# Optimization experiments

Measured on AMD Instinct MI355X. Metric: run time of the kernel, lower is better.

The kernel has to match this reference:

```python
"""Hybrid bidirectional encoder trunk with parallel head groups (Hymba-style), run for two request batches.

Each layer:
  h = RMSNorm(x)
  p = h @ W_in  (one combined projection whose columns are partitioned among three mixers)
    mixer A (short gated conv, D/4 channels):   gB * conv3_centred(gC * xA)
    mixer B (differential attention, D/2 width): (softmax(q1 k1^T) - lambda softmax(q2 k2^T)) v, sub-RMSNorm, *(1-lambda_init)
    mixer C (chunked spatial-gating MLP, D/4):   u * (W_s RMSNorm(v) + b) within 128-token chunks, per head group
  x = x + concat(A, B, C) @ W_out
  x = x + relu(RMSNorm(x) @ W_up)^2 @ W_down
Inputs:  x_prompt (BATCH, SEQ, D_MODEL), x_sample (DEC_BATCH, DEC_SEQ, D_MODEL), per-layer weights stacked on a leading DEPTH axis.
Outputs: (y_prompt (BATCH, SEQ, D_MODEL), y_sample (DEC_BATCH, DEC_SEQ, D_MODEL)).
"""
import math
import jax, jax.numpy as jnp
from jax import lax

D_MODEL = 2048
BATCH = 2
SEQ = 4096
DEPTH = 2
DEC_BATCH = 2
DEC_SEQ = 16384

CONV_CH = D_MODEL // 4
CONV_WIDTH = 3
ATT_HD = 64
ATT_VD = 2 * ATT_HD
ATT_WIDTH = D_MODEL // 2
ATT_HEADS = ATT_WIDTH // ATT_VD
ATT_QK = ATT_HEADS * 2 * ATT_HD
ROT_DIM = ATT_HD // 4
ROPE_THETA = 500000.0
Q_BLOCK = 128
MLP_WIDTH = D_MODEL // 4
CHUNK = 128
MLP_HD = 128
MLP_HEADS = MLP_WIDTH // MLP_HD
D_FF = 4 * D_MODEL
EPS = 1e-6
SPLIT_SIZES = (CONV_CH, CONV_CH, CONV_CH, ATT_QK, ATT_QK, ATT_WIDTH, MLP_WIDTH, MLP_WIDTH)
IN_WIDTH = 3 * CONV_CH + 2 * ATT_QK + ATT_WIDTH + 2 * MLP_WIDTH
MIX_WIDTH = CONV_CH + ATT_WIDTH + MLP_WIDTH


def rms_norm(x, g):
    xf = x.astype(jnp.float32)
    y = xf * lax.rsqrt(jnp.mean(xf * xf, axis=-1, keepdims=True) + EPS)
    return (y * g.astype(jnp.float32)).astype(x.dtype)


def rope_tables(s):
    inv = ROPE_THETA ** (-jnp.arange(0, ROT_DIM, 2, dtype=jnp.float32) / ROT_DIM)
    ang = jnp.arange(s, dtype=jnp.float32)[:, None] * inv[None, :]
    return jnp.cos(ang), jnp.sin(ang)


def apply_partial_rope(x, cos, sin):
    half = ROT_DIM // 2
    xf = x.astype(jnp.float32)
    x1 = xf[..., :half]
    x2 = xf[..., half:ROT_DIM]
    c = cos[None, :, None, None, :]
    s = sin[None, :, None, None, :]
    out = jnp.concatenate([x1 * c - x2 * s, x2 * c + x1 * s, xf[..., ROT_DIM:]], axis=-1)
    return out.astype(x.dtype)


def short_conv_mixer(xa, gb, gc, w_conv):
    z = gc * xa
    zp = jnp.pad(z, ((0, 0), (1, 1), (0, 0)))
    conv = w_conv[0] * zp[:, :-2] + w_conv[1] * zp[:, 1:-1] + w_conv[2] * zp[:, 2:]
    return gb * conv


def diff_attention(q, k, v, lam, g_subln, lambda_init):
    b, s = q.shape[0], q.shape[1]
    nb = s // Q_BLOCK
    qb = q.reshape(b, nb, Q_BLOCK, ATT_HEADS, 2, ATT_HD).swapaxes(0, 1)
    scale = ATT_HD ** -0.5

    def block(qblk):
        sc = jnp.einsum('bqhcd,bkhcd->bhcqk', qblk, k).astype(jnp.float32) * scale
        p = jax.nn.softmax(sc, axis=-1)
        a = p[:, :, 0] - lam * p[:, :, 1]
        return jnp.einsum('bhqk,bkhe->bqhe', a.astype(v.dtype), v)

    o = lax.map(block, qb)
    o = o.swapaxes(0, 1).reshape(b, s, ATT_HEADS, ATT_VD)
    o = rms_norm(o, g_subln) * (1.0 - lambda_init)
    return o.reshape(b, s, ATT_WIDTH)


def chunk_spatial_gating(u, v, w_s, b_s, g_v):
    b, s, _ = u.shape
    n = s // CHUNK
    vn = rms_norm(v.reshape(b, n, CHUNK, MLP_HEADS, MLP_HD), g_v)
    mixed = jnp.einsum('hqp,bnphd->bnqhd', w_s, vn) + b_s.T[None, None, :, :, None]
    return u * mixed.reshape(b, s, MLP_WIDTH)


def encoder_layer(x, l, cos, sin, norm1_g, w_in, conv_w, q_norm_g, k_norm_g,
                  lam_q1, lam_k1, lam_q2, lam_k2, subln_g, sgu_norm_g, sgu_w, sgu_b,
                  w_out, norm2_g, w_up, w_down):
    b, s, _ = x.shape
    h = rms_norm(x, norm1_g[l])
    proj = h @ w_in[l]
    points = []
    acc = 0
    for sz in SPLIT_SIZES[:-1]:
        acc += sz
        points.append(acc)
    a_x, a_b, a_c, q, k, v, c_u, c_v = jnp.split(proj, points, axis=-1)

    out_a = short_conv_mixer(a_x, a_b, a_c, conv_w[l])

    q = q.reshape(b, s, ATT_HEADS, 2, ATT_HD)
    k = k.reshape(b, s, ATT_HEADS, 2, ATT_HD)
    v = v.reshape(b, s, ATT_HEADS, ATT_VD)
    q = apply_partial_rope(rms_norm(q, q_norm_g[l]), cos, sin)
    k = apply_partial_rope(rms_norm(k, k_norm_g[l]), cos, sin)
    lambda_init = 0.8 - 0.6 * math.exp(-0.3 * l)
    lam = (jnp.exp(jnp.sum(lam_q1[l].astype(jnp.float32) * lam_k1[l].astype(jnp.float32)))
           - jnp.exp(jnp.sum(lam_q2[l].astype(jnp.float32) * lam_k2[l].astype(jnp.float32)))
           + lambda_init)
    out_b = diff_attention(q, k, v, lam, subln_g[l], lambda_init)

    out_c = chunk_spatial_gating(jax.nn.gelu(c_u), jax.nn.gelu(c_v), sgu_w[l], sgu_b[l], sgu_norm_g[l])

    mixed = jnp.concatenate([out_a, out_b, out_c], axis=-1)
    x = x + mixed @ w_out[l]

    h2 = rms_norm(x, norm2_g[l])
    x = x + jnp.square(jax.nn.relu(h2 @ w_up[l])) @ w_down[l]
    return x


def run_trunk(x, norm1_g, w_in, conv_w, q_norm_g, k_norm_g, lam_q1, lam_k1, lam_q2, lam_k2,
              subln_g, sgu_norm_g, sgu_w, sgu_b, w_out, norm2_g, w_up, w_down):
    cos, sin = rope_tables(x.shape[1])
    for l in range(DEPTH):
        x = encoder_layer(x, l, cos, sin, norm1_g, w_in, conv_w, q_norm_g, k_norm_g,
                          lam_q1, lam_k1, lam_q2, lam_k2, subln_g, sgu_norm_g, sgu_w, sgu_b,
                          w_out, norm2_g, w_up, w_down)
    return x


def setup_inputs(seed: int = 0) -> dict:
    key = jax.random.key(seed)
    ks = jax.random.split(key, 20)
    f32 = jnp.float32

    def nrm(k, shape, scale):
        return jax.random.normal(k, shape, f32) * scale

    def gain(k, shape):
        return 1.0 + 0.02 * jax.random.normal(k, shape, f32)

    return {
        "x_prompt": nrm(ks[0], (BATCH, SEQ, D_MODEL), 1.0),
        "x_sample": nrm(ks[1], (DEC_BATCH, DEC_SEQ, D_MODEL), 1.0),
        "norm1_g": gain(ks[2], (DEPTH, D_MODEL)),
        "w_in": nrm(ks[3], (DEPTH, D_MODEL, IN_WIDTH), D_MODEL ** -0.5),
        "conv_w": nrm(ks[4], (DEPTH, CONV_WIDTH, CONV_CH), CONV_WIDTH ** -0.5),
        "q_norm_g": gain(ks[5], (DEPTH, ATT_HD)),
        "k_norm_g": gain(ks[6], (DEPTH, ATT_HD)),
        "lam_q1": nrm(ks[7], (DEPTH, ATT_HD), 0.1),
        "lam_k1": nrm(ks[8], (DEPTH, ATT_HD), 0.1),
        "lam_q2": nrm(ks[9], (DEPTH, ATT_HD), 0.1),
        "lam_k2": nrm(ks[10], (DEPTH, ATT_HD), 0.1),
        "subln_g": gain(ks[11], (DEPTH, ATT_VD)),
        "sgu_norm_g": gain(ks[12], (DEPTH, MLP_HD)),
        "sgu_w": nrm(ks[13], (DEPTH, MLP_HEADS, CHUNK, CHUNK), CHUNK ** -0.5),
        "sgu_b": 1.0 + nrm(ks[14], (DEPTH, MLP_HEADS, CHUNK), 0.01),
        "w_out": nrm(ks[15], (DEPTH, MIX_WIDTH, D_MODEL), MIX_WIDTH ** -0.5),
        "norm2_g": gain(ks[16], (DEPTH, D_MODEL)),
        "w_up": nrm(ks[17], (DEPTH, D_MODEL, D_FF), D_MODEL ** -0.5),
        "w_down": nrm(ks[18], (DEPTH, D_FF, D_MODEL), D_FF ** -0.5),
    }


def reference(x_prompt, x_sample, norm1_g, w_in, conv_w, q_norm_g, k_norm_g, lam_q1, lam_k1,
              lam_q2, lam_k2, subln_g, sgu_norm_g, sgu_w, sgu_b, w_out, norm2_g, w_up, w_down):
    y_prompt = run_trunk(x_prompt, norm1_g, w_in, conv_w, q_norm_g, k_norm_g, lam_q1, lam_k1,
                         lam_q2, lam_k2, subln_g, sgu_norm_g, sgu_w, sgu_b, w_out, norm2_g,
                         w_up, w_down)
    y_sample = run_trunk(x_sample, norm1_g, w_in, conv_w, q_norm_g, k_norm_g, lam_q1, lam_k1,
                         lam_q2, lam_k2, subln_g, sgu_norm_g, sgu_w, sgu_b, w_out, norm2_g,
                         w_up, w_down)
    return (y_prompt, y_sample)
```

## Files before the change

kernel.hip:

```cpp
#include <hip/hip_runtime.h>
#include <hip/hip_cooperative_groups.h>
#include <hip/hip_bf16.h>
#include <cstdio>
#include <cstdint>
namespace cg = cooperative_groups;
namespace pg8 {
#define PG8_LAS __attribute__((address_space(3)))
typedef unsigned short bf16_t;
typedef short bf16x8 __attribute__((ext_vector_type(8)));
typedef float f32x4 __attribute__((ext_vector_type(4)));
typedef unsigned u32x4 __attribute__((ext_vector_type(4)));
constexpr int BM = 256, BK = 64, HALF = 128, HTB = HALF * BK * 2  , STAGE_BYTES = 8 * HTB, NXCD = 8, WGM = 8;

__host__ __device__ __forceinline__ int lds_byte(int r, int c) { const int st = (r >> 4) * 2 + (c >> 5), rr = r & 15, cc = c & 31, ob = rr * 64 + cc * 2; return st * 1024 + (ob ^ (((ob >> 9) & 1) << 5)); }
__host__ __device__ __forceinline__ void stage_rc(int b, int& R, int& C) { const int st = b / 1024, sb = b % 1024, swz = sb ^ (((sb >> 9) & 1) << 5); R = (st >> 1) * 16 + swz / 64; C = (st & 1) * 32 + (swz % 64) / 2; }
__host__ __device__ __forceinline__ int perm32(int rho) { const int n = rho >> 4, i = rho & 15; return 8 * (i >> 2) + 4 * n + (i & 3); }

struct Unit { int pm, pn; };
struct Gemm { const bf16_t* A; const bf16_t* Bt; int M, N, K; };

struct StaticOrder {
    int nM, nN, nwg, G, c;
    __host__ __device__ void init(int M, int N, int G_, int c_) { nM = M / BM; nN = N / BM; nwg = nM * nN; G = G_; c = c_; }
    __host__ __device__ bool next(int i, Unit& u) const {
// ... 85 lines not shown
    const char* cA = (const char*)g.A + (size_t)cur.pm * tstep; const char* cB = (const char*)g.Bt + (size_t)cur.pn * tstep;
    S.a_ready(cur);
    if constexpr (SP2) {
        PG8_STAGE(PG8_SB(0, 0), cB, voffB); PG8_STAGE(PG8_SB(0, 1), cB + hstep, voffB); PG8_STAGE(PG8_SA(0, 0), cA, voffA); PG8_STAGE(PG8_SA(0, 1), cA + hstep, voffA);
        if (wr == 1) PG8_BAR;
        PG8_WAIT_V(2); PG8_BAR;
        PG8_STAGE(PG8_SB(1, 0), cB + kstep, voffB); PG8_STAGE(PG8_SA(1, 0), cA + kstep, voffA); PG8_STAGE(PG8_SB(1, 1), cB + hstep + kstep, voffB);
        PG8_WAIT_V(6); PG8_BAR;
    } else {
        PG8_STAGE(PG8_SB(0, 0), cB, voffB); PG8_STAGE(PG8_SA(0, 0), cA, voffA); PG8_STAGE(PG8_SB(0, 1), cB + hstep, voffB); PG8_STAGE(PG8_SA(0, 1), cA + hstep, voffA);
        if (wr == 1) PG8_BAR;
        PG8_WAIT_V(4); PG8_BAR;
        PG8_STAGE(PG8_SB(1, 0), cB + kstep, voffB); PG8_STAGE(PG8_SA(1, 0), cA + kstep, voffA); PG8_STAGE(PG8_SB(1, 1), cB + hstep + kstep, voffB);
        PG8_WAIT_V(6); PG8_BAR;
    }
    for (;;) {
        const bool has_next = S.next(ui + 1, nxt);
        const char* nA = has_next ? (const char*)g.A + (size_t)nxt.pm * tstep : cA; const char* nB = has_next ? (const char*)g.Bt + (size_t)nxt.pn * tstep : cB;
        for (int t = 0; t < nt; t += 2) {
            const bool last = (t == nt - 2);
            const char* a1 = cA + (size_t)(t + 1) * kstep;
            const char* a2 = last ? nA : cA + (size_t)(t + 2) * kstep; const char* b2 = last ? nB : cB + (size_t)(t + 2) * kstep;
            const char* a3 = a2 + kstep; const char* b3 = b2 + kstep;
            if (last && has_next) S.a_ready(nxt);
            if constexpr (SP2) {
            PG8_LDB(B0, 0, 0); PG8_LDB(B1, 0, 1); PG8_SCHED; PG8_LDA(At, 0, 0); PG8_STAGE(PG8_SA(1, 1), a1 + hstep, voffA);
            PG8_WAIT_V(8); PG8_WAIT_L(0); PG8_BAR; PG8_MMA(0, 0, At, B0); PG8_MMA(0, 1, At, B1); PG8_BAR; PG8_SCHED;
            PG8_LDA(At, 0, 1); PG8_STAGE(PG8_SB(0, 0), b2, voffB); PG8_STAGE(PG8_SB(0, 1), b2 + hstep, voffB); PG8_STAGE(PG8_SA(0, 0), a2, voffA);
            PG8_WAIT_V(8); PG8_WAIT_L(0); PG8_BAR; PG8_MMA(1, 0, At, B0); PG8_MMA(1, 1, At, B1); PG8_BAR; PG8_SCHED;
            PG8_LDB(B0, 1, 0); PG8_LDB(B1, 1, 1); PG8_SCHED; PG8_LDA(At, 1, 0); PG8_STAGE(PG8_SA(0, 1), a2 + hstep, voffA);
            PG8_WAIT_V(8); PG8_WAIT_L(0); PG8_BAR; PG8_MMA(0, 0, At, B0); PG8_MMA(0, 1, At, B1); PG8_BAR; PG8_SCHED;
            PG8_LDA(At, 1, 1); PG8_STAGE(PG8_SB(1, 0), b3, voffB); PG8_STAGE(PG8_SB(1, 1), b3 + hstep, voffB); PG8_STAGE(PG8_SA(1, 0), a3, voffA);
            PG8_WAIT_V(8); PG8_WAIT_L(0); PG8_BAR; PG8_MMA(1, 0, At, B0); PG8_MMA(1, 1, At, B1); PG8_BAR; PG8_SCHED;
            } else {
            PG8_LDB(B0, 0, 0); PG8_SCHED; PG8_LDA(At, 0, 0); PG8_STAGE(PG8_SA(1, 1), a1 + hstep, voffA);
            PG8_WAIT_L(8); PG8_BAR; PG8_WAIT_L(0); PG8_MMA(0, 0, At, B0); PG8_BAR; PG8_SCHED;
            PG8_LDB(B1, 0, 1); PG8_STAGE(PG8_SB(0, 0), b2, voffB);
            PG8_BAR; PG8_WAIT_L(0); PG8_MMA(0, 1, At, B1); PG8_BAR;
            PG8_LDA(At, 0, 1); PG8_STAGE(PG8_SA(0, 0), a2, voffA);
            PG8_BAR; PG8_WAIT_L(0); PG8_MMA(1, 0, At, B0); PG8_BAR; PG8_SCHED;
            PG8_STAGE(PG8_SB(0, 1), b2 + hstep, voffB);
            PG8_WAIT_V(6); PG8_BAR; PG8_MMA(1, 1, At, B1); PG8_BAR;
            PG8_LDB(B0, 1, 0); PG8_SCHED; PG8_LDA(At, 1, 0); PG8_STAGE(PG8_SA(0, 1), a2 + hstep, voffA);
            PG8_WAIT_L(8); PG8_BAR; PG8_WAIT_L(0); PG8_MMA(0, 0, At, B0); PG8_BAR; PG8_SCHED;
            PG8_LDB(B1, 1, 1); PG8_STAGE(PG8_SB(1, 0), b3, voffB);
            PG8_BAR; PG8_WAIT_L(0); PG8_MMA(0, 1, At, B1); PG8_BAR;
            PG8_LDA(At, 1, 1); PG8_STAGE(PG8_SA(1, 0), a3, voffA);
            PG8_BAR; PG8_WAIT_L(0); PG8_MMA(1, 0, At, B0); PG8_BAR; PG8_SCHED;
            PG8_STAGE(PG8_SB(1, 1), b3 + hstep, voffB);
            PG8_WAIT_V(6); PG8_BAR; PG8_MMA(1, 1, At, B1); PG8_BAR;
            }
        }
        if constexpr (ALIGN_EPI) { if (wr == 0) PG8_BAR; }
        if constexpr (!Epi::AFTER_DRAIN) { E(acc, cur, wr, wc, fr, fq); S.done(cur); }
        if (!has_next) break;
#pragma unroll
        for (int a = 0; a < 2; ++a)
#pragma unroll
            for (int b = 0; b < 2; ++b)
#pragma unroll
                for (int m = 0; m < 4; ++m)
#pragma unroll
                    for (int n = 0; n < 2; ++n) acc[a][b][m][n] = (f32x4){0.f, 0.f, 0.f, 0.f};
        cur = nxt; cA = nA; cB = nB; ++ui;
        if constexpr (ALIGN_EPI) { if (wr == 1) PG8_BAR; }
    }
    PG8_WAIT_V(0);
    if constexpr (!ALIGN_EPI) { if (wr == 0) PG8_BAR; }
    PG8_BAR;
    if constexpr (Epi::AFTER_DRAIN) { E.fused(acc, cur, wr, wc, fr, fq, lds, wid, lane); S.done(cur); }
#undef PG8_SA
#undef PG8_SB
#undef PG8_STAGE
#undef PG8_LDA
#undef PG8_LDB
#undef PG8_MMA
#undef PG8_WAIT_V
#undef PG8_WAIT_L
#undef PG8_BAR
#undef PG8_SCHED
}
}

#ifndef PHM
#define PHM 127
#endif
#ifndef MK_SINGLE
#define MK_SINGLE 1
#endif
constexpr int DM = 2048, MP = 8192, M_ALL = 40960, SEQ_P = 4096, SEQ_S = 16384, INW = 5632, DFF = 8192, NLAYER = 2;
constexpr int OFF_AX = 0, OFF_AB = 512, OFF_AC = 1024, OFF_Q = 1536, OFF_K = 2560, OFF_V = 3584, OFF_CU = 4608, OFF_CV = 5120;
constexpr int MIX_A = 0, MIX_B = 512, MIX_C = 1536;
constexpr float EPS = 1e-6f;
constexpr float C2 = 0.18033688011112042f;
constexpr size_t MiB = 1u << 20;
constexpr size_t WS_WT = 1 * MiB, WT_LAYER = 94 * MiB, WT_IN = 0, WT_OUT = 22 * MiB, WT_UP = 30 * MiB, WT_DN = 62 * MiB;
constexpr size_t WS_XN = 190 * MiB, WS_H = 352 * MiB, WS_PROJ = 352 * MiB, WS_MIX = 792 * MiB, WS_END = 992 * MiB;
static_assert(WS_WT + 2 * WT_LAYER <= WS_XN && WS_XN + (size_t)M_ALL * DM * 2 <= WS_H && WS_PROJ + (size_t)M_ALL * INW * 2 <= WS_MIX && WS_MIX + (size_t)M_ALL * DM * 2 <= WS_END && WS_H + (size_t)M_ALL * DFF * 2 <= WS_END, "ws map");
constexpr int NWAVES = 8, LDS_BYTES = 147456;

typedef unsigned short bf16;
typedef unsigned v4u __attribute__((ext_vector_type(4)));
typedef unsigned v2u __attribute__((ext_vector_type(2)));
typedef float f32x4 __attribute__((ext_vector_type(4)));
#define DI __device__ __forceinline__

DI unsigned pk2(float lo, float hi) { return pg8::cvt_pk_bf16(lo, hi); }
DI float bflo(unsigned u) { return __uint_as_float(u << 16); }
DI float bfhi(unsigned u) { return __uint_as_float(u & 0xffff0000u); }
DI float wave_sum(float v) {
#pragma unroll
    for (int o = 1; o < 64; o <<= 1) v += __shfl_xor(v, o);
    return v;
}
DI float wave_max(float v) {
#pragma unroll
    for (int o = 1; o < 64; o <<= 1) v = fmaxf(v, __shfl_xor(v, o));
    return v;
}
DI float gelu_tanh(float x) {
    const float z = x * (0.7978845608028654f + 0.035677408136300125f * x * x);
    const float e = __builtin_amdgcn_exp2f(-2.8853900817779268f * z);
    return x * __builtin_amdgcn_rcpf(1.0f + e);
}

DI void transpose_item(const float* W, int K, int N, bf16* WT, float* scr, int item, int lane) {
    const int nblk = N / 32, kb = item / nblk, nb = item % nblk, k0 = 64 * kb, n0 = 32 * nb;
#pragma unroll 8
    for (int i = 0; i < 32; ++i) { const int kk = 2 * i + (lane >> 5); scr[kk * 33 + (lane & 31)] = W[(size_t)(k0 + kk) * N + n0 + (lane & 31)]; }
    asm volatile("s_waitcnt lgkmcnt(0)" ::: "memory");
    const int c = lane & 7;
#pragma unroll
    for (int j = 0; j < 4; ++j) { const int n = (lane >> 3) + 8 * j; const float* s = scr + (8 * c) * 33 + n;
        v4u o; o.x = pk2(s[0 * 33], s[1 * 33]); o.y = pk2(s[2 * 33], s[3 * 33]); o.z = pk2(s[4 * 33], s[5 * 33]); o.w = pk2(s[6 * 33], s[7 * 33]);
        *(v4u*)(WT + (size_t)(n0 + n) * K + k0 + 8 * c) = o; }
    asm volatile("s_waitcnt lgkmcnt(0)" ::: "memory");
}
DI void norm_row(const float* xrow, const float* g, bf16* orow, int lane) {
    const f32x4* xr = (const f32x4*)xrow + lane; const f32x4* gr = (const f32x4*)g + lane;
    f32x4 v[8]; float s = 0.f;
#pragma unroll
    for (int j = 0; j < 8; ++j) { v[j] = xr[64 * j]; s += (v[j].x * v[j].x + v[j].y * v[j].y) + (v[j].z * v[j].z + v[j].w * v[j].w); }
    const float rstd = 1.0f / sqrtf(wave_sum(s) * (1.f / DM) + EPS);
    v2u* o8 = (v2u*)orow + lane;
#pragma unroll
    for (int j = 0; j < 8; ++j) { const f32x4 gg = gr[64 * j]; v2u w; w.x = pk2(v[j].x * rstd * gg.x, v[j].y * rstd * gg.y); w.y = pk2(v[j].z * rstd * gg.z, v[j].w * rstd * gg.w); o8[64 * j] = w; }
}

__constant__ double ROPE_INV[8] = {1.0, 0.19392274474868576, 0.03760603093086393, 0.007292664737217109, 0.001414213562373095, 0.0002742481756762073, 5.318295896944988e-05, 1.031338537721246e-05};
DI void qk_row(bf16* P, int row, int pos, const float* qg, const float* kg, int lane) {
    bf16* p = P + (size_t)row * INW + OFF_Q + lane * 32;
    v4u raw[4];
#pragma unroll
    for (int i = 0; i < 4; ++i) raw[i] = *(const v4u*)(p + 8 * i);
    float x[32];
#pragma unroll
    for (int i = 0; i < 4; ++i) { x[8 * i + 0] = bflo(raw[i].x); x[8 * i + 1] = bfhi(raw[i].x); x[8 * i + 2] = bflo(raw[i].y); x[8 * i + 3] = bfhi(raw[i].y);
        x[8 * i + 4] = bflo(raw[i].z); x[8 * i + 5] = bfhi(raw[i].z); x[8 * i + 6] = bflo(raw[i].w); x[8 * i + 7] = bfhi(raw[i].w); }
    float ss = 0.f;
#pragma unroll
    for (int i = 0; i < 32; ++i) ss += x[i] * x[i];
    ss += __shfl_xor(ss, 1);
    const float rstd = 1.0f / sqrtf(ss * (1.f / 64.f) + EPS);
    const bool isq = lane < 32; const int half = lane & 1;
    const float* g = (isq ? qg : kg) + half * 32;
#pragma unroll
    for (int i = 0; i < 8; ++i) { const f32x4 gg = *(const f32x4*)(g + 4 * i); x[4 * i] *= rstd * gg.x; x[4 * i + 1] *= rstd * gg.y; x[4 * i + 2] *= rstd * gg.z; x[4 * i + 3] *= rstd * gg.w; }
    const double t = (double)pos * ROPE_INV[lane & 7] * 0.15915494309189535;
    const float fr = (float)(t - rint(t));
    const float cs = __builtin_amdgcn_cosf(fr), sn = __builtin_amdgcn_sinf(fr);
#pragma unroll
    for (int i = 0; i < 8; ++i) { const float c = __shfl(cs, i), s = __shfl(sn, i);
        if (half == 0) { const float a = x[i], b = x[i + 8]; x[i] = a * c - b * s; x[i + 8] = b * c + a * s; } }
    const float sc = isq ? C2 : 1.0f;
#pragma unroll
    for (int i = 0; i < 4; ++i) { v4u w; w.x = pk2(x[8 * i] * sc, x[8 * i + 1] * sc); w.y = pk2(x[8 * i + 2] * sc, x[8 * i + 3] * sc); w.z = pk2(x[8 * i + 4] * sc, x[8 * i + 5] * sc); w.w = pk2(x[8 * i + 6] * sc, x[8 * i + 7] * sc);
        *(v4u*)(p + 8 * i) = w; }
}
DI void unpack8(const v4u r, float* x) { x[0] = bflo(r.x); x[1] = bfhi(r.x); x[2] = bflo(r.y); x[3] = bfhi(r.y); x[4] = bflo(r.z); x[5] = bfhi(r.z); x[6] = bflo(r.w); x[7] = bfhi(r.w); }
DI void conv_row(const bf16* P, bf16* MIX, int row, int pos, int S, const float* cw, int lane) {
    const bf16* p = P + (size_t)row * INW + lane * 8;
    const v4u z4 = {0u, 0u, 0u, 0u};
    const v4u xa0 = *(const v4u*)(p + OFF_AX), gc0 = *(const v4u*)(p + OFF_AC), gb0 = *(const v4u*)(p + OFF_AB);
    const v4u xam = pos > 0 ? *(const v4u*)(p - INW + OFF_AX) : z4, gcm = pos > 0 ? *(const v4u*)(p - INW + OFF_AC) : z4;
    const v4u xap = pos < S - 1 ? *(const v4u*)(p + INW + OFF_AX) : z4, gcp = pos < S - 1 ? *(const v4u*)(p + INW + OFF_AC) : z4;
    float a0[8], c0[8], b0[8], am[8], cm[8], ap[8], cp[8];
    unpack8(xa0, a0); unpack8(gc0, c0); unpack8(gb0, b0); unpack8(xam, am); unpack8(gcm, cm); unpack8(xap, ap); unpack8(gcp, cp);
    float w0[8], w1[8], w2[8];
#pragma unroll
    for (int i = 0; i < 2; ++i) { const f32x4 a = *(const f32x4*)(cw + lane * 8 + 4 * i), b = *(const f32x4*)(cw + 512 + lane * 8 + 4 * i), c = *(const f32x4*)(cw + 1024 + lane * 8 + 4 * i);
        w0[4 * i] = a.x; w0[4 * i + 1] = a.y; w0[4 * i + 2] = a.z; w0[4 * i + 3] = a.w; w1[4 * i] = b.x; w1[4 * i + 1] = b.y; w1[4 * i + 2] = b.z; w1[4 * i + 3] = b.w;
        w2[4 * i] = c.x; w2[4 * i + 1] = c.y; w2[4 * i + 2] = c.z; w2[4 * i + 3] = c.w; }
    float o[8];
#pragma unroll
    for (int j = 0; j < 8; ++j) o[j] = b0[j] * (w0[j] * (cm[j] * am[j]) + w1[j] * (c0[j] * a0[j]) + w2[j] * (cp[j] * ap[j]));
    v4u w; w.x = pk2(o[0], o[1]); w.y = pk2(o[2], o[3]); w.z = pk2(o[4], o[5]); w.w = pk2(o[6], o[7]);
    *(v4u*)(MIX + (size_t)row * DM + MIX_A + lane * 8) = w;
}

namespace att {
using bf16x8 = __attribute__((ext_vector_type(8))) short;
using s16x4  = __attribute__((ext_vector_type(4))) short;
using f32x16 = __attribute__((ext_vector_type(16))) float;
using u32x4  = __attribute__((ext_vector_type(4))) unsigned;
constexpr int KVBLK = 64;
constexpr int SHM_V = 16384, SHM_K = 16384, SCR_OFF = 65536;
#define KSWZ(row, colB) ((row) * 256 + ((colB) ^ (((row) & 7) << 4)))
#define SBAR() __builtin_amdgcn_sched_barrier(0)
DI int crow(int r, int hi) { return (r & 3) + 8 * (r >> 2) + 4 * hi; }
DI unsigned cvtpk(float lo, float hi) { unsigned r; asm volatile("v_cvt_pk_bf16_f32 %0, %1, %2" : "=v"(r) : "v"(lo), "v"(hi)); return r; }
DI int v_st(int k, int c) { const int kk = (k & ~0xC) | ((k & 4) << 1) | ((k & 8) >> 1); return ((kk >> 3) * 4 + (c >> 5)) * 512 + ((kk & 7) * 32 + (c & 31)) * 2; }
DI int v_rd_base(int lane) { return ((lane & 3) << 3) | (((lane >> 2) & 3) << 6) | (((lane >> 4) & 1) << 5) | (((lane >> 5) & 1) << 8); }
constexpr int v_rd_off(int d0, int ks, int half) { return d0 * 512 + ks * 4096 + half * 2048; }
template <int OFF> DI s16x4 tr_read(int vb) { s16x4 r; asm volatile("ds_read_b64_tr_b16 %0, %1 offset:%2" : "=&v"(r) : "v"(vb), "i"(OFF) : "memory"); return r; }
template <int D0> DI void pv_one(f32x16& od, int vb, bf16x8 pa0, bf16x8 pa1, bf16x8 pa2, bf16x8 pa3) {
  const s16x4 l0 = tr_read<v_rd_off(D0, 0, 0)>(vb), h0 = tr_read<v_rd_off(D0, 0, 1)>(vb), l1 = tr_read<v_rd_off(D0, 1, 0)>(vb), h1 = tr_read<v_rd_off(D0, 1, 1)>(vb);
  const s16x4 l2 = tr_read<v_rd_off(D0, 2, 0)>(vb), h2 = tr_read<v_rd_off(D0, 2, 1)>(vb), l3 = tr_read<v_rd_off(D0, 3, 0)>(vb), h3 = tr_read<v_rd_off(D0, 3, 1)>(vb);
  asm volatile("s_waitcnt lgkmcnt(0)" ::: "memory"); SBAR();
#define PK(L, H) (bf16x8){L[0], L[1], L[2], L[3], H[0], H[1], H[2], H[3]}
  od = __builtin_amdgcn_mfma_f32_32x32x16_bf16(pa0, PK(l0, h0), od, 0, 0, 0);
  od = __builtin_amdgcn_mfma_f32_32x32x16_bf16(pa1, PK(l1, h1), od, 0, 0, 0);
  od = __builtin_amdgcn_mfma_f32_32x32x16_bf16(pa2, PK(l2, h2), od, 0, 0, 0);
  od = __builtin_amdgcn_mfma_f32_32x32x16_bf16(pa3, PK(l3, h3), od, 0, 0, 0);
#undef PK
}
DI void pv_d0(f32x16* o, int vb, bf16x8 pa0, bf16x8 pa1, bf16x8 pa2, bf16x8 pa3) {
  pv_one<0>(o[0], vb, pa0, pa1, pa2, pa3); pv_one<1>(o[1], vb, pa0, pa1, pa2, pa3); pv_one<2>(o[2], vb, pa0, pa1, pa2, pa3); pv_one<3>(o[3], vb, pa0, pa1, pa2, pa3);
}
DI void qkt(f32x16& p0, f32x16& p1, const char* Ks, const bf16x8* qr, int r32, int hi, int c, float negmb) {
#pragma unroll
  for (int r = 0; r < 16; ++r) { p0[r] = negmb; p1[r] = negmb; }
#pragma unroll
  for (int d0 = 0; d0 < 4; ++d0) { const int cb = (c * 64 + d0 * 16 + hi * 8) * 2;
    const bf16x8 b0 = *reinterpret_cast<const bf16x8*>(Ks + KSWZ(r32, cb));
    const bf16x8 b1 = *reinterpret_cast<const bf16x8*>(Ks + KSWZ(32 + r32, cb));
    p0 = __builtin_amdgcn_mfma_f32_32x32x16_bf16(b0, qr[d0], p0, 0, 0, 0);
    p1 = __builtin_amdgcn_mfma_f32_32x32x16_bf16(b1, qr[d0], p1, 0, 0, 0); }
}
DI void expA(f32x16& p0) {
#pragma unroll
  for (int r = 0; r < 16; ++r) p0[r] = __builtin_amdgcn_exp2f(p0[r]);
}
DI void finishSM(f32x16& p0, f32x16& p1, float& l_reg, bf16x8& pa0, bf16x8& pa1, bf16x8& pa2, bf16x8& pa3) {
#pragma unroll
  for (int r = 0; r < 16; ++r) p1[r] = __builtin_amdgcn_exp2f(p1[r]);
  float ps = 0.f;
#pragma unroll
  for (int r = 0; r < 16; ++r) ps += p0[r];
#pragma unroll
  for (int r = 0; r < 16; ++r) ps += p1[r];
  l_reg += ps;
#define PK4(P, BASE, OUT) do { unsigned a0 = cvtpk(P[BASE + 0], P[BASE + 1]), a1 = cvtpk(P[BASE + 2], P[BASE + 3]);   \
    unsigned b0 = cvtpk(P[BASE + 4], P[BASE + 5]), b1 = cvtpk(P[BASE + 6], P[BASE + 7]);                              \
    auto r0 = __builtin_amdgcn_permlane32_swap(a0, b0, false, false); auto r1 = __builtin_amdgcn_permlane32_swap(a1, b1, false, false); \
    u32x4 w = {r0[0], r1[0], r0[1], r1[1]}; OUT = *reinterpret_cast<bf16x8*>(&w); } while (0)
  PK4(p0, 0, pa0); PK4(p0, 8, pa1); PK4(p1, 0, pa2); PK4(p1, 8, pa3);
#undef PK4
}
DI void attn_unit(const bf16* __restrict__ Qb, const bf16* __restrict__ Kh, const bf16* __restrict__ Vh, bf16* __restrict__ Ob, int seq, char* lds,
                  float negmb, float lam, const float* __restrict__ gsub, float post) {
  int tid = threadIdx.x; asm volatile("" : "+v"(tid));
  const int wid = tid >> 6, lane = tid & 63, r32 = lane & 31, hi = lane >> 5, c = wid >> 2, wq = wid & 3;
  char* V_lds = lds; char* K_lds = lds + 2 * SHM_V;
  float* wsf = (float*)(lds + SCR_OFF) + wid * 64;
  float l_reg = 0.f; f32x16 o[4] = {}; bf16x8 qr[4];
  const bf16* Qw = Qb + (size_t)(wq * 32 + r32) * INW + c * 64 + hi * 8;
#pragma unroll
  for (int d0 = 0; d0 < 4; ++d0) qr[d0] = *reinterpret_cast<const bf16x8*>(Qw + d0 * 16);
  const int sr = tid >> 4, sc = (tid & 15) * 8, vst0 = v_st(sr, sc), vst1 = v_st(32 + sr, sc);
  const int vb0 = (int)(uintptr_t)V_lds + v_rd_base(lane);
  constexpr int SDEPTH = 1, SE = 0, SO = SDEPTH - 1;
  struct { bf16x8 vs0, vs1, ks0, ks1; } sr_[SDEPTH];
#define SLOAD(i, k0) do { sr_[i].vs0 = *reinterpret_cast<const bf16x8*>(&Vh[(size_t)((k0) + sr) * INW + sc]); sr_[i].vs1 = *reinterpret_cast<const bf16x8*>(&Vh[(size_t)((k0) + 32 + sr) * INW + sc]); \
    sr_[i].ks0 = *reinterpret_cast<const bf16x8*>(&Kh[(size_t)((k0) + sr) * INW + sc]); sr_[i].ks1 = *reinterpret_cast<const bf16x8*>(&Kh[(size_t)((k0) + 32 + sr) * INW + sc]); } while (0)
#define SWRITE(b, i) do { *(bf16x8*)(V_lds + (b) * SHM_V + vst0) = sr_[i].vs0; *(bf16x8*)(V_lds + (b) * SHM_V + vst1) = sr_[i].vs1; const int kc = sc * 2; \
    *(bf16x8*)(K_lds + (b) * SHM_K + KSWZ(sr, kc)) = sr_[i].ks0; *(bf16x8*)(K_lds + (b) * SHM_K + KSWZ(32 + sr, kc)) = sr_[i].ks1; } while (0)
#define SWAIT() do { if constexpr (SDEPTH == 2) asm volatile("s_waitcnt vmcnt(4)" ::: "memory"); else asm volatile("s_waitcnt vmcnt(0)" ::: "memory"); } while (0)
  f32x16 pA0, pA1, pB0, pB1; bf16x8 pa0, pa1, pa2, pa3; const int NT = seq / KVBLK;
  SLOAD(SE, 0); asm volatile("s_waitcnt vmcnt(0)" ::: "memory"); SWRITE(0, SE); __syncthreads();
  qkt(pA0, pA1, K_lds, qr, r32, hi, c, negmb); expA(pA0);
  SLOAD(SO, KVBLK); if constexpr (SDEPTH == 2) { if (2 < NT) SLOAD(SE, 2 * KVBLK); }
  SWAIT(); SWRITE(1, SO); __syncthreads();
  for (int j = 1; j + 1 < NT; j += 2) {
    SBAR(); qkt(pB0, pB1, K_lds + SHM_K, qr, r32, hi, c, negmb);
    finishSM(pA0, pA1, l_reg, pa0, pa1, pa2, pa3); SBAR();
    SLOAD(SO, (j + SDEPTH) * KVBLK); SBAR();
    pv_d0(o, vb0, pa0, pa1, pa2, pa3); expA(pB0);
    __syncthreads(); SWAIT(); SWRITE(0, SE);
    __syncthreads();
    SBAR(); qkt(pA0, pA1, K_lds, qr, r32, hi, c, negmb);
    finishSM(pB0, pB1, l_reg, pa0, pa1, pa2, pa3); SBAR();
    if (SDEPTH == 1 || j + 3 < NT) SLOAD(SE, (j + 1 + SDEPTH) * KVBLK); SBAR();
    pv_d0(o, vb0 + SHM_V, pa0, pa1, pa2, pa3); expA(pA0);
    __syncthreads(); SWAIT(); SWRITE(1, SO);
    __syncthreads();
  }
  SBAR(); qkt(pB0, pB1, K_lds + SHM_K, qr, r32, hi, c, negmb);
  finishSM(pA0, pA1, l_reg, pa0, pa1, pa2, pa3); SBAR();
  pv_d0(o, vb0, pa0, pa1, pa2, pa3); expA(pB0);
  finishSM(pB0, pB1, l_reg, pa0, pa1, pa2, pa3); SBAR();
  pv_d0(o, vb0 + SHM_V, pa0, pa1, pa2, pa3);
#undef SLOAD
#undef SWRITE
#undef SWAIT
  int lane_e = lane; asm volatile("" : "+v"(lane_e));
  {
  const int lane = lane_e, r32 = lane & 31, hi = lane >> 5;
  { auto rr = __builtin_amdgcn_permlane32_swap(__float_as_uint(l_reg), __float_as_uint(l_reg), false, false); l_reg = __uint_as_float(rr[0]) + __uint_as_float(rr[1]); }
  if (hi == 0) wsf[r32] = l_reg;
  asm volatile("s_waitcnt lgkmcnt(0)" ::: "memory");
  __syncthreads();
  float* X = (float*)lds + wq * 4096;
  if (c == 1) {
#pragma unroll
    for (int r = 0; r < 16; ++r) { const float rl = __builtin_amdgcn_rcpf(wsf[crow(r, hi)]);
#pragma unroll
      for (int d0 = 0; d0 < 4; ++d0) X[(d0 * 16 + r) * 64 + lane] = o[d0][r] * rl; }
  }
  __syncthreads();
  if (c == 0) {
    float g4[4];
#pragma unroll
    for (int d0 = 0; d0 < 4; ++d0) g4[d0] = gsub[32 * d0 + r32] * post;
#pragma unroll
    for (int r = 0; r < 16; ++r) { const float rl = __builtin_amdgcn_rcpf(wsf[crow(r, hi)]); float dv[4]; float s = 0.f;
#pragma unroll
      for (int d0 = 0; d0 < 4; ++d0) { dv[d0] = o[d0][r] * rl - lam * X[(d0 * 16 + r) * 64 + lane]; s += dv[d0] * dv[d0]; }
#pragma unroll
      for (int off = 1; off < 32; off <<= 1) s += __shfl_xor(s, off);
      const float rs = 1.0f / sqrtf(s * (1.f / 128.f) + EPS); bf16* orow = Ob + (size_t)(wq * 32 + crow(r, hi)) * DM + r32;
#pragma unroll
      for (int d0 = 0; d0 < 4; ++d0) orow[32 * d0] = (bf16)(pk2(dv[d0] * rs * g4[d0], 0.f) & 0xffffu); }
  }
  }
  __syncthreads();
}
#undef SBAR
}

DI void sgu_unit(const bf16* P, bf16* MIX, int chunk, int hd, const float* Ws, const float* bs, const float* gv, char* lds) {
    using att::bf16x8; using att::f32x16;
    int tid = threadIdx.x; asm volatile("" : "+v"(tid));
    const int wid = tid >> 6, lane = tid & 63, r32 = lane & 31, hi = lane >> 5;
    bf16* vnT = (bf16*)lds;
    { const int p = tid >> 2, qtr = tid & 3; const bf16* src = P + (size_t)(chunk * 128 + p) * INW + OFF_CV + hd * 128 + qtr * 32;
      v4u raw[4];
#pragma unroll
      for (int i = 0; i < 4; ++i) raw[i] = *(const v4u*)(src + 8 * i);
      float x[32];
#pragma unroll
      for (int i = 0; i < 4; ++i) unpack8(raw[i], x + 8 * i);
      float ss = 0.f;
#pragma unroll
      for (int i = 0; i < 32; ++i) { x[i] = gelu_tanh(x[i]); ss += x[i] * x[i]; }
      ss += __shfl_xor(ss, 1); ss += __shfl_xor(ss, 2);
      const float rstd = 1.0f / sqrtf(ss * (1.f / 128.f) + EPS);
#pragma unroll
      for (int i = 0; i < 32; ++i) { const float v = x[i] * rstd * gv[qtr * 32 + i]; vnT[(qtr * 32 + i) * 136 + p] = (bf16)(pk2(v, 0.f) & 0xffffu); }
    }
    __syncthreads();
    const int qb = wid >> 1;
    bf16x8 a[8];
#pragma unroll
    for (int ks = 0; ks < 8; ++ks) { const float* w = Ws + (size_t)(32 * qb + r32) * 128 + 16 * ks + 8 * hi; const f32x4 w0 = *(const f32x4*)w, w1 = *(const f32x4*)(w + 4);
        att::u32x4 u = {pk2(w0.x, w0.y), pk2(w0.z, w0.w), pk2(w1.x, w1.y), pk2(w1.z, w1.w)}; a[ks] = *reinterpret_cast<bf16x8*>(&u); }
#pragma unroll
    for (int dd = 0; dd < 2; ++dd) { const int db = 2 * (wid & 1) + dd;
        f32x16 acc = {};
#pragma unroll
        for (int ks = 0; ks < 8; ++ks) { const bf16x8 b = *reinterpret_cast<const bf16x8*>(vnT + (32 * db + r32) * 136 + 16 * ks + 8 * hi);
            acc = __builtin_amdgcn_mfma_f32_32x32x16_bf16(a[ks], b, acc, 0, 0, 0); }
        const int d = 32 * db + r32;
#pragma unroll
        for (int i = 0; i < 16; ++i) { const int q = 32 * qb + att::crow(i, hi); const size_t tok = (size_t)chunk * 128 + q;
            const float uval = gelu_tanh(__uint_as_float((unsigned)P[tok * INW + OFF_CU + hd * 128 + d] << 16));
            MIX[tok * DM + MIX_C + hd * 128 + d] = (bf16)(pk2(uval * (acc[i] + bs[q]), 0.f) & 0xffffu); }
    }
    __syncthreads();
}

struct Args { const float* in[19]; float* out; unsigned char* ws; int ph_lo, ph_hi; };
constexpr int N_PHASES = 1 + 8 * NLAYER - 1;

__global__ void __launch_bounds__(NWAVES * 64, 2) mk_fwd(Args args) {
    extern __shared__ __attribute__((aligned(16))) unsigned char lds[];
    cg::grid_group grid = cg::this_grid();
    const int G = gridDim.x; const int bx = blockIdx.x; const int vcu = (G % 8 == 0) ? (bx % 8) * (G / 8) + bx / 8 : bx;
    const int NGW = G * NWAVES;
    unsigned char* ws = args.ws;
    const float* xp = args.in[0]; const float* xs = args.in[1];
    float* out = args.out;
    bf16* XN = (bf16*)(ws + WS_XN); bf16* PROJ = (bf16*)(ws + WS_PROJ); bf16* MIX = (bf16*)(ws + WS_MIX); bf16* HB = (bf16*)(ws + WS_H);

    for (int ph = args.ph_lo; ph < args.ph_hi; ++ph) {
        int tid = threadIdx.x; asm volatile("" : "+v"(tid));
        const int lane = tid & 63, wave = __builtin_amdgcn_readfirstlane(tid >> 6), gw = vcu * NWAVES + wave;
        const int l = (ph - 1) >> 3, k = (ph == 0) ? -1 : ((ph - 1) & 7);
        const unsigned char* wl = ws + WS_WT + (size_t)(l < 0 ? 0 : l) * WT_LAYER;
        if (ph == 0) {
#if PHM & 1
            float* scr = (float*)(lds + wave * 16384);
            constexpr int I_IN = 32 * 176, I_OUT = 32 * 64, I_UP = 32 * 256, I_DN = 128 * 64, I_L = I_IN + I_OUT + I_UP + I_DN;
            for (int it = gw; it < NLAYER * I_L; it += NGW) {
                const int ll = it / I_L; int r = it % I_L; unsigned char* wb = ws + WS_WT + (size_t)ll * WT_LAYER;
                if (r < I_IN) { transpose_item(args.in[3] + (size_t)ll * DM * INW, DM, INW, (bf16*)(wb + WT_IN), scr, r, lane); continue; } r -= I_IN;
                if (r < I_OUT) { transpose_item(args.in[15] + (size_t)ll * DM * DM, DM, DM, (bf16*)(wb + WT_OUT), scr, r, lane); continue; } r -= I_OUT;
                if (r < I_UP) { transpose_item(args.in[17] + (size_t)ll * DM * DFF, DM, DFF, (bf16*)(wb + WT_UP), scr, r, lane); continue; } r -= I_UP;
                transpose_item(args.in[18] + (size_t)ll * DFF * DM, DFF, DM, (bf16*)(wb + WT_DN), scr, r, lane);
            }
            for (int m = gw; m < M_ALL; m += NGW) norm_row(m < MP ? xp + (size_t)m * DM : xs + (size_t)(m - MP) * DM, args.in[2], XN + (size_t)m * DM, lane);
#endif
        } else if (k == 0) {
#if PHM & 2
            pg8::Gemm g{XN, (const bf16*)(wl + WT_IN), M_ALL, INW, DM}; pg8::StaticOrder S; S.init(M_ALL, INW, G, bx);
            pg8::EpiBf16<0> E{PROJ, INW};
            pg8::gemm_phase<pg8::EpiBf16<0>, pg8::StaticOrder, true, true>((PG8_LAS unsigned char*)lds, g, S, E);
#endif
        } else if (k == 1) {
#if PHM & 4
            const float* qg = args.in[5] + l * 64; const float* kg = args.in[6] + l * 64; const float* cw = args.in[4] + l * 1536;
            for (int m = gw; m < M_ALL; m += NGW) {
                const int pos = m < MP ? (m & (SEQ_P - 1)) : ((m - MP) & (SEQ_S - 1)); const int S = m < MP ? SEQ_P : SEQ_S;
                qk_row(PROJ, m, pos, qg, kg, lane);
                conv_row(PROJ, MIX, m, pos, S, cw, lane);
            }
            for (int u = vcu; u < (M_ALL / 128) * 4; u += G) { const int chunk = u >> 2, hd = u & 3;
                sgu_unit(PROJ, MIX, chunk, hd, args.in[13] + ((size_t)l * 4 + hd) * 128 * 128, args.in[14] + (l * 4 + hd) * 128, args.in[12] + l * 128, (char*)lds); }
#endif
        } else if (k == 2) {
#if PHM & 8
            const float linit = (l == 0) ? 0.2f : 0.35550906759096934f;
            const float s1 = wave_sum(args.in[7][l * 64 + lane] * args.in[8][l * 64 + lane]), s2 = wave_sum(args.in[9][l * 64 + lane] * args.in[10][l * 64 + lane]);
            const float lam = __uint_as_float(__builtin_amdgcn_readfirstlane(__float_as_uint(expf(s1) - expf(s2) + linit)));
            const float gq = wave_max(fabsf(args.in[5][l * 64 + lane])), gk = wave_max(fabsf(args.in[6][l * 64 + lane]));
            const float negmb = __uint_as_float(__builtin_amdgcn_readfirstlane(__float_as_uint(-(C2 * 64.0f * gq * gk))));
            for (int t = vcu; t < 2560; t += G) {
                int pair, qb, seq, seqrow0;
                if (t < 2048) { const int i = t >> 8, v = t & 255; const int idx = (v >> 5) * 256 + i * 32 + (v & 31); pair = idx >> 7; qb = idx & 127; seq = SEQ_S; seqrow0 = MP + (pair >> 3) * SEQ_S; }
                else { const int t2 = t - 2048, i = t2 >> 8, v = t2 & 255; pair = 2 * (v >> 5) + i; qb = v & 31; seq = SEQ_P; seqrow0 = (pair >> 3) * SEQ_P; }
                const int h = pair & 7; const size_t row0 = (size_t)seqrow0 + (size_t)qb * 128;
                att::attn_unit(PROJ + row0 * INW + OFF_Q + h * 128, PROJ + (size_t)seqrow0 * INW + OFF_K + h * 128, PROJ + (size_t)seqrow0 * INW + OFF_V + h * 128,
                               MIX + row0 * DM + MIX_B + h * 128, seq, (char*)lds, negmb, lam, args.in[11] + l * 128, 1.0f - linit);
            }
#endif
        } else if (k == 3 || k == 6) {
#if PHM & 16
            pg8::Gemm g; if (k == 3) g = pg8::Gemm{MIX, (const bf16*)(wl + WT_OUT), M_ALL, DM, DM}; else g = pg8::Gemm{HB, (const bf16*)(wl + WT_DN), M_ALL, DM, DFF};
            pg8::StaticOrder S; S.init(M_ALL, DM, G, bx);
            pg8::EpiResF32 E; if (k == 3 && l == 0) E = pg8::EpiResF32{xp, xs, MP / 256, out, DM}; else E = pg8::EpiResF32{out, out, 0, out, DM};
            pg8::gemm_phase<pg8::EpiResF32, pg8::StaticOrder, true, true>((PG8_LAS unsigned char*)lds, g, S, E);
#endif
        } else if (k == 4 || k == 7) {
#if PHM & 32
            const float* gn = (k == 4) ? args.in[16] + l * DM : args.in[2] + (l + 1) * DM;
            for (int m = gw; m < M_ALL; m += NGW) norm_row(out + (size_t)m * DM, gn, XN + (size_t)m * DM, lane);
#endif
        } else {
#if PHM & 64
            pg8::Gemm g{XN, (const bf16*)(wl + WT_UP), M_ALL, DFF, DM}; pg8::StaticOrder S; S.init(M_ALL, DFF, G, bx);
            pg8::EpiBf16<2> E{HB, DFF};
            pg8::gemm_phase<pg8::EpiBf16<2>, pg8::StaticOrder, true, true>((PG8_LAS unsigned char*)lds, g, S, E);
#endif
        }
        if (ph + 1 < args.ph_hi) grid.sync();
    }
}

extern "C" void kernel_launch(void* const* d_in, const int* in_sizes, int n_in, void* d_out, int out_size, void* d_ws, size_t ws_size, hipStream_t stream) {
    static int grid = 0;
    if (grid == 0) {
        if (n_in != 19 || out_size != M_ALL * DM || ws_size < WS_END) { fprintf(stderr, "kernel_launch: unexpected shapes: n_in %d out %d ws %zu (need %zu)\n", n_in, out_size, ws_size, (size_t)WS_END); grid = -1; return; }
        int dev = 0, cus = 0, per_cu = 0;
        if (hipGetDevice(&dev) != hipSuccess || hipDeviceGetAttribute(&cus, hipDeviceAttributeMultiprocessorCount, dev) != hipSuccess) { fprintf(stderr, "kernel_launch: device query failed\n"); grid = -1; return; }
        if (hipFuncSetAttribute((const void*)mk_fwd, hipFuncAttributeMaxDynamicSharedMemorySize, LDS_BYTES) != hipSuccess) { fprintf(stderr, "kernel_launch: hipFuncSetAttribute failed\n"); grid = -1; return; }
        if (hipOccupancyMaxActiveBlocksPerMultiprocessor(&per_cu, (const void*)mk_fwd, NWAVES * 64, LDS_BYTES) != hipSuccess || per_cu < 1) { fprintf(stderr, "kernel_launch: occupancy query gave %d\n", per_cu); per_cu = 1; }
        (void)hipGetLastError();
        grid = cus * 1;
        fprintf(stderr, "kernel_launch: grid %d (cus %d, per_cu %d)\n", grid, cus, per_cu);
    }
    if (grid < 0) return;
    Args a{};
    for (int i = 0; i < 19; ++i) a.in[i] = (const float*)d_in[i];
    a.out = (float*)d_out; a.ws = (unsigned char*)d_ws;
#if MK_SINGLE
    a.ph_lo = 0; a.ph_hi = N_PHASES;
    { void* kargs[] = {&a}; hipError_t e = hipLaunchCooperativeKernel((const void*)mk_fwd, dim3(grid), dim3(NWAVES * 64), kargs, LDS_BYTES, stream);
      if (e != hipSuccess) fprintf(stderr, "kernel_launch: cooperative launch failed: %s\n", hipGetErrorString(e)); }
#else
    for (int ph = 0; ph < N_PHASES; ++ph) { a.ph_lo = ph; a.ph_hi = ph + 1; void* kargs[] = {&a};
        hipError_t e = hipLaunchCooperativeKernel((const void*)mk_fwd, dim3(grid), dim3(NWAVES * 64), kargs, LDS_BYTES, stream);
        if (e != hipSuccess) { fprintf(stderr, "kernel_launch: cooperative launch %d failed: %s\n", ph, hipGetErrorString(e)); break; } }
#endif
}
```

Measured before the change: 15.47 ms.

## Stream attention K/V through a triple-buffered LDS ring via direct global-to-LDS loads

Rewrites the attention inner loop so K and V tiles go straight from global memory into a three-slot LDS ring with global_load_lds, replacing the register-staged load/store path. K is prefetched two blocks ahead and V one block ahead, with a single waitcnt+barrier per iteration instead of several __syncthreads. It also adds a no-shift softmax variant chosen when the precomputed bound is small, widens one transpose loop unroll, and adds probe macros (default off) that repeat phases for timing. The ring needs more LDS, so the scratch offset moves.

```diff
diff --git a/kernel.hip b/kernel.hip
--- a/kernel.hip
+++ b/kernel.hip
@@ -191,6 +191,15 @@
 }
 }
 
+#ifndef PROBE_REP_ATT
+#define PROBE_REP_ATT 1
+#endif
+#ifndef PROBE_REP_UP
+#define PROBE_REP_UP 1
+#endif
+#ifndef PROBE_XSYNC
+#define PROBE_XSYNC 0
+#endif
 #ifndef PHM
 #define PHM 127
 #endif
@@ -235,7 +244,7 @@
 
 DI void transpose_item(const float* W, int K, int N, bf16* WT, float* scr, int item, int lane) {
     const int nblk = N / 32, kb = item / nblk, nb = item % nblk, k0 = 64 * kb, n0 = 32 * nb;
-#pragma unroll 8
+#pragma unroll 32
     for (int i = 0; i < 32; ++i) { const int kk = 2 * i + (lane >> 5); scr[kk * 33 + (lane & 31)] = W[(size_t)(k0 + kk) * N + n0 + (lane & 31)]; }
     asm volatile("s_waitcnt lgkmcnt(0)" ::: "memory");
     const int c = lane & 7;
@@ -313,7 +322,7 @@
 using f32x16 = __attribute__((ext_vector_type(16))) float;
 using u32x4  = __attribute__((ext_vector_type(4))) unsigned;
 constexpr int KVBLK = 64;
-constexpr int SHM_V = 16384, SHM_K = 16384, SCR_OFF = 65536;
+constexpr int SHM_V = 16384, SHM_K = 16384, SCR_OFF = 98304;
 #define KSWZ(row, colB) ((row) * 256 + ((colB) ^ (((row) & 7) << 4)))
 #define SBAR() __builtin_amdgcn_sched_barrier(0)
 DI int crow(int r, int hi) { return (r & 3) + 8 * (r >> 2) + 4 * hi; }
@@ -336,9 +345,11 @@
 DI void pv_d0(f32x16* o, int vb, bf16x8 pa0, bf16x8 pa1, bf16x8 pa2, bf16x8 pa3) {
   pv_one<0>(o[0], vb, pa0, pa1, pa2, pa3); pv_one<1>(o[1], vb, pa0, pa1, pa2, pa3); pv_one<2>(o[2], vb, pa0, pa1, pa2, pa3); pv_one<3>(o[3], vb, pa0, pa1, pa2, pa3);
 }
-DI void qkt(f32x16& p0, f32x16& p1, const char* Ks, const bf16x8* qr, int r32, int hi, int c, float negmb) {
-#pragma unroll
-  for (int r = 0; r < 16; ++r) { p0[r] = negmb; p1[r] = negmb; }
+template <bool SHIFT> DI void qkt(f32x16& p0, f32x16& p1, const char* Ks, const bf16x8* qr, int r32, int hi, int c, float negmb) {
+  if constexpr (SHIFT) {
+#pragma unroll
+    for (int r = 0; r < 16; ++r) { p0[r] = negmb; p1[r] = negmb; }
+  } else { p0 = f32x16{}; p1 = f32x16{}; }
 #pragma unroll
   for (int d0 = 0; d0 < 4; ++d0) { const int cb = (c * 64 + d0 * 16 + hi * 8) * 2;
     const bf16x8 b0 = *reinterpret_cast<const bf16x8*>(Ks + KSWZ(r32, cb));
@@ -366,52 +377,55 @@
   PK4(p0, 0, pa0); PK4(p0, 8, pa1); PK4(p1, 0, pa2); PK4(p1, 8, pa3);
 #undef PK4
 }
-DI void attn_unit(const bf16* __restrict__ Qb, const bf16* __restrict__ Kh, const bf16* __restrict__ Vh, bf16* __restrict__ Ob, int seq, char* lds,
+DI void glds16(const void* gsrc, unsigned lds_dst) { unsigned keep;
+  asm volatile("s_mov_b32 %0, m0\n\ts_mov_b32 m0, %2\n\ts_nop 0\n\tglobal_load_lds_dwordx4 %1, off\n\ts_mov_b32 m0, %0" : "=&s"(keep) : "v"(gsrc), "s"(lds_dst) : "memory"); }
+#define WAIT_BAR(N) asm volatile("s_waitcnt vmcnt(" #N ") lgkmcnt(0)\n\ts_barrier" ::: "memory")
+template <bool SHIFT> DI void attn_unit(const bf16* __restrict__ Qb, const bf16* __restrict__ Kh, const bf16* __restrict__ Vh, bf16* __restrict__ Ob, int seq, char* lds,
                   float negmb, float lam, const float* __restrict__ gsub, float post) {
   int tid = threadIdx.x; asm volatile("" : "+v"(tid));
-  const int wid = tid >> 6, lane = tid & 63, r32 = lane & 31, hi = lane >> 5, c = wid >> 2, wq = wid & 3;
-  char* V_lds = lds; char* K_lds = lds + 2 * SHM_V;
+  const int lane = tid & 63, r32 = lane & 31, hi = lane >> 5; const int wid = __builtin_amdgcn_readfirstlane(tid >> 6), c = wid >> 2, wq = wid & 3;
+  char* K_ring = lds; char* V_ring = lds + 3 * SHM_K;
   float* wsf = (float*)(lds + SCR_OFF) + wid * 64;
+  const unsigned lds0 = (unsigned)(uintptr_t)lds;
   float l_reg = 0.f; f32x16 o[4] = {}; bf16x8 qr[4];
   const bf16* Qw = Qb + (size_t)(wq * 32 + r32) * INW + c * 64 + hi * 8;
 #pragma unroll
   for (int d0 = 0; d0 < 4; ++d0) qr[d0] = *reinterpret_cast<const bf16x8*>(Qw + d0 * 16);
-  const int sr = tid >> 4, sc = (tid & 15) * 8, vst0 = v_st(sr, sc), vst1 = v_st(32 + sr, sc);
-  const int vb0 = (int)(uintptr_t)V_lds + v_rd_base(lane);
-  constexpr int SDEPTH = 1, SE = 0, SO = SDEPTH - 1;
-  struct { bf16x8 vs0, vs1, ks0, ks1; } sr_[SDEPTH];
-#define SLOAD(i, k0) do { sr_[i].vs0 = *reinterpret_cast<const bf16x8*>(&Vh[(size_t)((k0) + sr) * INW + sc]); sr_[i].vs1 = *reinterpret_cast<const bf16x8*>(&Vh[(size_t)((k0) + 32 + sr) * INW + sc]); \
-    sr_[i].ks0 = *reinterpret_cast<const bf16x8*>(&Kh[(size_t)((k0) + sr) * INW + sc]); sr_[i].ks1 = *reinterpret_cast<const bf16x8*>(&Kh[(size_t)((k0) + 32 + sr) * INW + sc]); } while (0)
-#define SWRITE(b, i) do { *(bf16x8*)(V_lds + (b) * SHM_V + vst0) = sr_[i].vs0; *(bf16x8*)(V_lds + (b) * SHM_V + vst1) = sr_[i].vs1; const int kc = sc * 2; \
-    *(bf16x8*)(K_lds + (b) * SHM_K + KSWZ(sr, kc)) = sr_[i].ks0; *(bf16x8*)(K_lds + (b) * SHM_K + KSWZ(32 + sr, kc)) = sr_[i].ks1; } while (0)
-#define SWAIT() do { if constexpr (SDEPTH == 2) asm volatile("s_waitcnt vmcnt(4)" ::: "memory"); else asm volatile("s_waitcnt vmcnt(0)" ::: "memory"); } while (0)
+  const bf16* ksrc0; const bf16* ksrc1; const bf16* vsrc0; const bf16* vsrc1;
+  { const int row0 = 8 * wid + (lane >> 4), row1 = row0 + 4, cp = lane & 15;
+    ksrc0 = Kh + (size_t)row0 * INW + ((cp ^ (row0 & 7)) << 3); ksrc1 = Kh + (size_t)row1 * INW + ((cp ^ (row1 & 7)) << 3);
+    const int kk = 8 * wid + ((lane & 31) >> 2), kkey = (kk & ~0xC) | ((kk & 4) << 1) | ((kk & 8) >> 1), cc = (lane >> 5) * 32 + (lane & 3) * 8;
+    vsrc0 = Vh + (size_t)kkey * INW + cc; vsrc1 = vsrc0 + 64; }
+  const unsigned kdst = lds0 + (unsigned)wid * 2048u, vdst = lds0 + 3u * SHM_K + (unsigned)wid * 2048u;
+#define DMA_K(t, slot) do { const size_t to_ = (size_t)(t) * (KVBLK * INW); const unsigned d_ = (unsigned)__builtin_amdgcn_readfirstlane(kdst + (unsigned)(slot)); glds16(ksrc0 + to_, d_); glds16(ksrc1 + to_, d_ + 1024u); } while (0)
+#define DMA_V(t, slot) do { const size_t to_ = (size_t)(t) * (KVBLK * INW); const unsigned d_ = (unsigned)__builtin_amdgcn_readfirstlane(vdst + (unsigned)(slot)); glds16(vsrc0 + to_, d_); glds16(vsrc1 + to_, d_ + 1024u); } while (0)
+  const int vb0 = (int)(lds0 + 3u * SHM_K) + v_rd_base(lane);
   f32x16 pA0, pA1, pB0, pB1; bf16x8 pa0, pa1, pa2, pa3; const int NT = seq / KVBLK;
-  SLOAD(SE, 0); asm volatile("s_waitcnt vmcnt(0)" ::: "memory"); SWRITE(0, SE); __syncthreads();
-  qkt(pA0, pA1, K_lds, qr, r32, hi, c, negmb); expA(pA0);
-  SLOAD(SO, KVBLK); if constexpr (SDEPTH == 2) { if (2 < NT) SLOAD(SE, 2 * KVBLK); }
-  SWAIT(); SWRITE(1, SO); __syncthreads();
+  int s0 = 0, s1 = SHM_K, s2 = 2 * SHM_K;
+#define ROT() do { const int t_ = s0; s0 = s1; s1 = s2; s2 = t_; } while (0)
+  DMA_K(0, 0); DMA_K(1, SHM_K); DMA_V(0, 0);
+  WAIT_BAR(4);
+  DMA_K(2, 2 * SHM_K); DMA_V(1, SHM_K);
+  qkt<SHIFT>(pA0, pA1, K_ring, qr, r32, hi, c, negmb); expA(pA0);
+#define ITER(CUR0, CUR1, PRV0, PRV1, j) do { \
+    WAIT_BAR(4); \
+    { const int tk_ = ((j) + 2 < NT) ? (j) + 2 : NT - 1, tv_ = ((j) + 1 < NT) ? (j) + 1 : NT - 1; DMA_K(tk_, s0); DMA_V(tv_, s2); } \
+    SBAR(); qkt<SHIFT>(CUR0, CUR1, K_ring + s1, qr, r32, hi, c, negmb); \
+    finishSM(PRV0, PRV1, l_reg, pa0, pa1, pa2, pa3); SBAR(); \
+    pv_d0(o, vb0 + s0, pa0, pa1, pa2, pa3); expA(CUR0); \
+    ROT(); } while (0)
   for (int j = 1; j + 1 < NT; j += 2) {
-    SBAR(); qkt(pB0, pB1, K_lds + SHM_K, qr, r32, hi, c, negmb);
-    finishSM(pA0, pA1, l_reg, pa0, pa1, pa2, pa3); SBAR();
-    SLOAD(SO, (j + SDEPTH) * KVBLK); SBAR();
-    pv_d0(o, vb0, pa0, pa1, pa2, pa3); expA(pB0);
-    __syncthreads(); SWAIT(); SWRITE(0, SE);
-    __syncthreads();
-    SBAR(); qkt(pA0, pA1, K_lds, qr, r32, hi, c, negmb);
-    finishSM(pB0, pB1, l_reg, pa0, pa1, pa2, pa3); SBAR();
-    if (SDEPTH == 1 || j + 3 < NT) SLOAD(SE, (j + 1 + SDEPTH) * KVBLK); SBAR();
-    pv_d0(o, vb0 + SHM_V, pa0, pa1, pa2, pa3); expA(pA0);
-    __syncthreads(); SWAIT(); SWRITE(1, SO);
-    __syncthreads();
+    ITER(pB0, pB1, pA0, pA1, j);
+    ITER(pA0, pA1, pB0, pB1, j + 1);
   }
-  SBAR(); qkt(pB0, pB1, K_lds + SHM_K, qr, r32, hi, c, negmb);
-  finishSM(pA0, pA1, l_reg, pa0, pa1, pa2, pa3); SBAR();
-  pv_d0(o, vb0, pa0, pa1, pa2, pa3); expA(pB0);
+  ITER(pB0, pB1, pA0, pA1, NT - 1);
+  WAIT_BAR(0);
   finishSM(pB0, pB1, l_reg, pa0, pa1, pa2, pa3); SBAR();
-  pv_d0(o, vb0 + SHM_V, pa0, pa1, pa2, pa3);
-#undef SLOAD
-#undef SWRITE
-#undef SWAIT
+  pv_d0(o, vb0 + s0, pa0, pa1, pa2, pa3);
+#undef ITER
+#undef ROT
+#undef DMA_K
+#undef DMA_V
   int lane_e = lane; asm volatile("" : "+v"(lane_e));
   {
   const int lane = lane_e, r32 = lane & 31, hi = lane >> 5;
@@ -543,12 +557,17 @@
             const float lam = __uint_as_float(__builtin_amdgcn_readfirstlane(__float_as_uint(expf(s1) - expf(s2) + linit)));
             const float gq = wave_max(fabsf(args.in[5][l * 64 + lane])), gk = wave_max(fabsf(args.in[6][l * 64 + lane]));
             const float negmb = __uint_as_float(__builtin_amdgcn_readfirstlane(__float_as_uint(-(C2 * 64.0f * gq * gk))));
+            for (int rep = 0; rep < PROBE_REP_ATT; ++rep)
             for (int t = vcu; t < 2560; t += G) {
                 int pair, qb, seq, seqrow0;
                 if (t < 2048) { const int i = t >> 8, v = t & 255; const int idx = (v >> 5) * 256 + i * 32 + (v & 31); pair = idx >> 7; qb = idx & 127; seq = SEQ_S; seqrow0 = MP + (pair >> 3) * SEQ_S; }
                 else { const int t2 = t - 2048, i = t2 >> 8, v = t2 & 255; pair = 2 * (v >> 5) + i; qb = v & 31; seq = SEQ_P; seqrow0 = (pair >> 3) * SEQ_P; }
                 const int h = pair & 7; const size_t row0 = (size_t)seqrow0 + (size_t)qb * 128;
-                att::attn_unit(PROJ + row0 * INW + OFF_Q + h * 128, PROJ + (size_t)seqrow0 * INW + OFF_K + h * 128, PROJ + (size_t)seqrow0 * INW + OFF_V + h * 128,
+                if (negmb >= -64.0f)
+                att::attn_unit<false>(PROJ + row0 * INW + OFF_Q + h * 128, PROJ + (size_t)seqrow0 * INW + OFF_K + h * 128, PROJ + (size_t)seqrow0 * INW + OFF_V + h * 128,
+                               MIX + row0 * DM + MIX_B + h * 128, seq, (char*)lds, 0.f, lam, args.in[11] + l * 128, 1.0f - linit);
+                else
+                att::attn_unit<true>(PROJ + row0 * INW + OFF_Q + h * 128, PROJ + (size_t)seqrow0 * INW + OFF_K + h * 128, PROJ + (size_t)seqrow0 * INW + OFF_V + h * 128,
                                MIX + row0 * DM + MIX_B + h * 128, seq, (char*)lds, negmb, lam, args.in[11] + l * 128, 1.0f - linit);
             }
 #endif
@@ -568,10 +587,11 @@
 #if PHM & 64
             pg8::Gemm g{XN, (const bf16*)(wl + WT_UP), M_ALL, DFF, DM}; pg8::StaticOrder S; S.init(M_ALL, DFF, G, bx);
             pg8::EpiBf16<2> E{HB, DFF};
+            for (int rep = 0; rep < PROBE_REP_UP; ++rep)
             pg8::gemm_phase<pg8::EpiBf16<2>, pg8::StaticOrder, true, true>((PG8_LAS unsigned char*)lds, g, S, E);
 #endif
         }
-        if (ph + 1 < args.ph_hi) grid.sync();
+        if (ph + 1 < args.ph_hi) { grid.sync(); for (int e = 0; e < PROBE_XSYNC; ++e) grid.sync(); }
     }
 }
 
```

Result: faster. 15.01 ms (-2.9%).
